# Performance work log

Measured on AMD Instinct MI355X. Metric: run time of the kernel, lower is better.

Reference implementation:

```python
"""Hybrid streaming-encoder trunk: 4 interleaved layers with sandwich RMSNorm.

Even layers use a short gated convolution mixer (LFM2 style). Odd layers use a chunked
gMLP spatial-gating mixer. Every layer also has a 4-head cross-attention into 256 memory
tokens. Each layer's single combined input projection is partitioned into
[mixer paths | memory-attention queries | SiLU gate]. The mixer output and the memory
read are concatenated, multiplied by SiLU(gate), passed through one output projection,
post-normed, and added to the residual.

Inputs:  x (BATCH, SEQ, D_MODEL), mem (BATCH, 256, D_MODEL), plus the parameters.
Output:  (BATCH, SEQ, D_MODEL)
"""
import jax, jax.numpy as jnp
from jax import lax

D_MODEL = 4096
BATCH = 1
SEQ = 16384
DEPTH = 4

N_MIXERS = 2
N_MEM = 256
MIX_WIDTH = D_MODEL
MEM_HEADS = 4
MEM_WIDTH = MIX_WIDTH // 4
MEM_HEAD_DIM = MEM_WIDTH // MEM_HEADS
BRANCH_WIDTH = MIX_WIDTH - MEM_WIDTH
CONV_WIDTH = 3
GMLP_BLOCK = 128
GMLP_GROUPS = 8
GMLP_GROUP_DIM = BRANCH_WIDTH // GMLP_GROUPS
CONV_IN_WIDTH = 3 * BRANCH_WIDTH + MEM_WIDTH + MIX_WIDTH
GMLP_IN_WIDTH = 2 * BRANCH_WIDTH + MEM_WIDTH + MIX_WIDTH
N_CONV_LAYERS = (DEPTH + 1) // 2
N_GMLP_LAYERS = DEPTH // 2
RMS_EPS = 1e-6
LN_EPS = 1e-5


def rms_norm(x, g):
    xf = x.astype(jnp.float32)
    y = xf * lax.rsqrt(jnp.mean(xf * xf, axis=-1, keepdims=True) + RMS_EPS)
    return (y * g.astype(jnp.float32)).astype(x.dtype)


def layer_norm(x, g, b):
    xf = x.astype(jnp.float32)
    mu = jnp.mean(xf, axis=-1, keepdims=True)
    xc = xf - mu
    y = xc * lax.rsqrt(jnp.mean(xc * xc, axis=-1, keepdims=True) + LN_EPS)
    return (y * g.astype(jnp.float32) + b.astype(jnp.float32)).astype(x.dtype)


def memory_attention(q, mem, mem_g, w_kv):
    b, s, _ = q.shape
    m = mem.shape[1]
    kv = rms_norm(mem, mem_g) @ w_kv
    k, v = jnp.split(kv, 2, axis=-1)
    q = q.reshape(b, s, MEM_HEADS, MEM_HEAD_DIM)
    k = k.reshape(b, m, MEM_HEADS, MEM_HEAD_DIM)
    v = v.reshape(b, m, MEM_HEADS, MEM_HEAD_DIM)
    scores = jnp.einsum('bshd,bmhd->bhsm', q, k).astype(jnp.float32) * (MEM_HEAD_DIM ** -0.5)
    p = jax.nn.softmax(scores, axis=-1).astype(v.dtype)
    o = jnp.einsum('bhsm,bmhd->bshd', p, v)
    return o.reshape(b, s, MEM_WIDTH)


def causal_short_conv(h, w):
    s = h.shape[1]
    hp = jnp.pad(h, ((0, 0), (CONV_WIDTH - 1, 0), (0, 0)))
    out = hp[:, 0:s] * w[0]
    for k in range(1, CONV_WIDTH):
        out = out + hp[:, k:k + s] * w[k]
    return out


def conv_branch(paths, w_conv):
    b_gate, c_gate, h = jnp.split(paths, 3, axis=-1)
    return b_gate * causal_short_conv(c_gate * h, w_conv)


def gmlp_branch(paths, ln_g, ln_b, w_s, b_s):
    z = jax.nn.gelu(paths)
    u, v = jnp.split(z, 2, axis=-1)
    v = layer_norm(v, ln_g, ln_b)
    b, s, _ = v.shape
    n_blocks = s // GMLP_BLOCK
    v = v.reshape(b, n_blocks, GMLP_BLOCK, GMLP_GROUPS, GMLP_GROUP_DIM)
    mask = jnp.tril(jnp.ones((GMLP_BLOCK, GMLP_BLOCK), dtype=bool))
    w = jnp.where(mask[None], w_s, jnp.zeros_like(w_s))
    f = jnp.einsum('gts,bnsgd->bntgd', w, v) + jnp.transpose(b_s)[None, None, :, :, None]
    return u * f.reshape(b, s, BRANCH_WIDTH)


def setup_inputs(seed: int = 0) -> dict:
    key = jax.random.key(seed)
    ks = jax.random.split(key, 16)
    f32 = jnp.float32
    x = jax.random.normal(ks[0], (BATCH, SEQ, D_MODEL), f32)
    mem = jax.random.normal(ks[1], (BATCH, N_MEM, D_MODEL), f32)
    pre_norm_g = 1.0 + 0.1 * jax.random.normal(ks[2], (DEPTH, D_MODEL), f32)
    post_norm_g = 1.0 + 0.1 * jax.random.normal(ks[3], (DEPTH, D_MODEL), f32)
    mem_norm_g = 1.0 + 0.1 * jax.random.normal(ks[4], (DEPTH, D_MODEL), f32)
    w_mem_kv = jax.random.normal(ks[5], (DEPTH, D_MODEL, 2 * MEM_WIDTH), f32) * D_MODEL ** -0.5
    w_out = jax.random.normal(ks[6], (DEPTH, MIX_WIDTH, D_MODEL), f32) * MIX_WIDTH ** -0.5
    conv_w_in = jax.random.normal(ks[7], (N_CONV_LAYERS, D_MODEL, CONV_IN_WIDTH), f32) * D_MODEL ** -0.5
    conv_w = jax.random.normal(ks[8], (N_CONV_LAYERS, CONV_WIDTH, BRANCH_WIDTH), f32) * CONV_WIDTH ** -0.5
    gmlp_w_in = jax.random.normal(ks[9], (N_GMLP_LAYERS, D_MODEL, GMLP_IN_WIDTH), f32) * D_MODEL ** -0.5
    gmlp_ln_g = 1.0 + 0.1 * jax.random.normal(ks[10], (N_GMLP_LAYERS, BRANCH_WIDTH), f32)
    gmlp_ln_b = 0.02 * jax.random.normal(ks[11], (N_GMLP_LAYERS, BRANCH_WIDTH), f32)
    gmlp_w_s = jax.random.normal(ks[12], (N_GMLP_LAYERS, GMLP_GROUPS, GMLP_BLOCK, GMLP_BLOCK), f32) * GMLP_BLOCK ** -0.5
    gmlp_b_s = 1.0 + 0.1 * jax.random.normal(ks[13], (N_GMLP_LAYERS, GMLP_GROUPS, GMLP_BLOCK), f32)
    return {"x": x, "mem": mem, "pre_norm_g": pre_norm_g, "post_norm_g": post_norm_g,
            "mem_norm_g": mem_norm_g, "w_mem_kv": w_mem_kv, "w_out": w_out,
            "conv_w_in": conv_w_in, "conv_w": conv_w, "gmlp_w_in": gmlp_w_in,
            "gmlp_ln_g": gmlp_ln_g, "gmlp_ln_b": gmlp_ln_b, "gmlp_w_s": gmlp_w_s,
            "gmlp_b_s": gmlp_b_s}


def reference(x, mem, pre_norm_g, post_norm_g, mem_norm_g, w_mem_kv, w_out,
              conv_w_in, conv_w, gmlp_w_in, gmlp_ln_g, gmlp_ln_b, gmlp_w_s, gmlp_b_s):
    for i in range(DEPTH):
        h = rms_norm(x, pre_norm_g[i])
        j = i // N_MIXERS
        if i % N_MIXERS == 0:
            proj = h @ conv_w_in[j]
            paths, q, z = jnp.split(proj, [3 * BRANCH_WIDTH, 3 * BRANCH_WIDTH + MEM_WIDTH], axis=-1)
            branch = conv_branch(paths, conv_w[j])
        else:
            proj = h @ gmlp_w_in[j]
            paths, q, z = jnp.split(proj, [2 * BRANCH_WIDTH, 2 * BRANCH_WIDTH + MEM_WIDTH], axis=-1)
            branch = gmlp_branch(paths, gmlp_ln_g[j], gmlp_ln_b[j], gmlp_w_s[j], gmlp_b_s[j])
        mem_out = memory_attention(q, mem, mem_norm_g[i], w_mem_kv[i])
        y = jnp.concatenate([branch, mem_out], axis=-1) * jax.nn.silu(z)
        y = y @ w_out[i]
        x = x + rms_norm(y, post_norm_g[i])
    return x
```

## Files before the change

### kernel.hip

```cpp
#include <hip/hip_runtime.h>
#include <cstdio>
#include <cstdint>
namespace pg8 {
#define PG8_LAS __attribute__((address_space(3)))
typedef unsigned short bf16_t;
typedef short bf16x8 __attribute__((ext_vector_type(8)));
typedef float f32x4 __attribute__((ext_vector_type(4)));
typedef unsigned u32x4 __attribute__((ext_vector_type(4)));
constexpr int BM = 256, BK = 64, HALF = 128, HTB = HALF * BK * 2  , STAGE_BYTES = 8 * HTB, NXCD = 8, WGM = 8;

__host__ __device__ __forceinline__ int lds_byte(int r, int c) { const int st = (r >> 4) * 2 + (c >> 5), rr = r & 15, cc = c & 31, ob = rr * 64 + cc * 2; return st * 1024 + (ob ^ (((ob >> 9) & 1) << 5)); }
__host__ __device__ __forceinline__ void stage_rc(int b, int& R, int& C) { const int st = b / 1024, sb = b % 1024, swz = sb ^ (((sb >> 9) & 1) << 5); R = (st >> 1) * 16 + swz / 64; C = (st & 1) * 32 + (swz % 64) / 2; }
__host__ __device__ __forceinline__ int perm32(int rho) { const int n = rho >> 4, i = rho & 15; return 8 * (i >> 2) + 4 * n + (i & 3); }

struct Unit { int pm, pn; };
struct Gemm { const bf16_t* A; const bf16_t* Bt; int M, N, K; };

struct StaticOrder {
    int nM, nN, nwg, G, c;
    __host__ __device__ void init(int M, int N, int G_, int c_) { nM = M / BM; nN = N / BM; nwg = nM * nN; G = G_; c = c_; }
    __host__ __device__ bool next(int i, Unit& u) const {
        const long L = (long)i * G + c; if (L >= nwg) return false;
        int wgid = (int)L; { const int q = nwg / NXCD, r = nwg % NXCD, xcd = wgid % NXCD, off = wgid / NXCD; wgid = (xcd < r ? xcd * (q + 1) : r * (q + 1) + (xcd - r) * q) + off; }
        const int nig = WGM * nN, gid = wgid / nig, fm = gid * WGM, gsz = (nM - fm) < WGM ? (nM - fm) : WGM;
        u.pm = fm + ((wgid % nig) % gsz); u.pn = (wgid % nig) / gsz; return true;
    }
    __device__ __forceinline__ void a_ready(const Unit&) const {}
    __device__ __forceinline__ void done(const Unit&) const {}
};


__device__ __forceinline__ unsigned cvt_pk_bf16(float lo, float hi) { unsigned r; asm("v_cvt_pk_bf16_f32 %0, %1, %2" : "=v"(r) : "v"(lo), "v"(hi)); return r; }
__device__ __forceinline__ float silu_f(float z) { return z * __builtin_amdgcn_rcpf(1.0f + __builtin_amdgcn_exp2f(-1.44269504f * z)); }
__device__ __forceinline__ float gelu_f(float x) { const float u = x * (0.7978845608f + 0.0356774081f * x * x); return x * __builtin_amdgcn_rcpf(1.0f + __builtin_amdgcn_exp2f(-2.88539008f * u)); }
__device__ __forceinline__ unsigned short f2bf1(float f) { unsigned u = __builtin_bit_cast(unsigned, f); return (unsigned short)((u + 0x7fffu + ((u >> 16) & 1u)) >> 16); }

struct EpiProj {
    static constexpr bool PERM = false, AFTER_DRAIN = false;
    bf16_t* base; float* vst; int gm;
    static constexpr size_t OFF_A2 = (size_t)48 << 20, OFF_Q = (size_t)96 << 20, OFF_SZ = (size_t)112 << 20;
    __device__ __forceinline__ void operator()(const f32x4 (&acc)[2][2][4][2], const Unit& u, int wr, int wc, int fr, int fq) const {
        asm volatile("" : "+v"(fr), "+v"(fq));
        const int pn = u.pn; int kind, p;
// ... 96 lines not shown
#define PG8_WAIT_L(n) asm volatile("s_waitcnt lgkmcnt(" #n ")" ::: "memory")
#define PG8_BAR __builtin_amdgcn_s_barrier()
#define PG8_SCHED __builtin_amdgcn_sched_barrier(0)
    Unit cur, nxt; int ui = 0;
    if (!S.next(0, cur)) return;
    f32x4 acc[2][2][4][2];
#pragma unroll
    for (int a = 0; a < 2; ++a)
#pragma unroll
        for (int b = 0; b < 2; ++b)
#pragma unroll
            for (int m = 0; m < 4; ++m)
#pragma unroll
                for (int n = 0; n < 2; ++n) acc[a][b][m][n] = (f32x4){0.f, 0.f, 0.f, 0.f};
    bf16x8 At[4][2], B0[2][2], B1[2][2];
    const char* cA = (const char*)g.A + (size_t)cur.pm * tstep; const char* cB = (const char*)g.Bt + (size_t)cur.pn * tstep;
    S.a_ready(cur);
    if constexpr (SP2) {
        PG8_STAGE(PG8_SB(0, 0), cB, voffB); PG8_STAGE(PG8_SB(0, 1), cB + hstep, voffB); PG8_STAGE(PG8_SA(0, 0), cA, voffA); PG8_STAGE(PG8_SA(0, 1), cA + hstep, voffA);
        if (wr == 1) PG8_BAR;
        PG8_WAIT_V(2); PG8_BAR;
        PG8_STAGE(PG8_SB(1, 0), cB + kstep, voffB); PG8_STAGE(PG8_SA(1, 0), cA + kstep, voffA); PG8_STAGE(PG8_SB(1, 1), cB + hstep + kstep, voffB);
        PG8_WAIT_V(6); PG8_BAR;
    } else {
        PG8_STAGE(PG8_SB(0, 0), cB, voffB); PG8_STAGE(PG8_SA(0, 0), cA, voffA); PG8_STAGE(PG8_SB(0, 1), cB + hstep, voffB); PG8_STAGE(PG8_SA(0, 1), cA + hstep, voffA);
        if (wr == 1) PG8_BAR;
        PG8_WAIT_V(4); PG8_BAR;
        PG8_STAGE(PG8_SB(1, 0), cB + kstep, voffB); PG8_STAGE(PG8_SA(1, 0), cA + kstep, voffA); PG8_STAGE(PG8_SB(1, 1), cB + hstep + kstep, voffB);
        PG8_WAIT_V(6); PG8_BAR;
    }
    for (;;) {
        const bool has_next = S.next(ui + 1, nxt);
        const char* nA = has_next ? (const char*)g.A + (size_t)nxt.pm * tstep : cA; const char* nB = has_next ? (const char*)g.Bt + (size_t)nxt.pn * tstep : cB;
        for (int t = 0; t < nt; t += 2) {
            const bool last = (t == nt - 2);
            const char* a1 = cA + (size_t)(t + 1) * kstep;
            const char* a2 = last ? nA : cA + (size_t)(t + 2) * kstep; const char* b2 = last ? nB : cB + (size_t)(t + 2) * kstep;
            const char* a3 = a2 + kstep; const char* b3 = b2 + kstep;
            if (last && has_next) S.a_ready(nxt);
            if constexpr (SP2) {
            PG8_LDB(B0, 0, 0); PG8_LDB(B1, 0, 1); PG8_SCHED; PG8_LDA(At, 0, 0); PG8_STAGE(PG8_SA(1, 1), a1 + hstep, voffA);
            PG8_WAIT_V(8); PG8_WAIT_L(0); PG8_BAR; PG8_MMA(0, 0, At, B0); PG8_MMA(0, 1, At, B1); PG8_BAR; PG8_SCHED;
            PG8_LDA(At, 0, 1); PG8_STAGE(PG8_SB(0, 0), b2, voffB); PG8_STAGE(PG8_SB(0, 1), b2 + hstep, voffB); PG8_STAGE(PG8_SA(0, 0), a2, voffA);
            PG8_WAIT_V(8); PG8_WAIT_L(0); PG8_BAR; PG8_MMA(1, 0, At, B0); PG8_MMA(1, 1, At, B1); PG8_BAR; PG8_SCHED;
            PG8_LDB(B0, 1, 0); PG8_LDB(B1, 1, 1); PG8_SCHED; PG8_LDA(At, 1, 0); PG8_STAGE(PG8_SA(0, 1), a2 + hstep, voffA);
            PG8_WAIT_V(8); PG8_WAIT_L(0); PG8_BAR; PG8_MMA(0, 0, At, B0); PG8_MMA(0, 1, At, B1); PG8_BAR; PG8_SCHED;
            PG8_LDA(At, 1, 1); PG8_STAGE(PG8_SB(1, 0), b3, voffB); PG8_STAGE(PG8_SB(1, 1), b3 + hstep, voffB); PG8_STAGE(PG8_SA(1, 0), a3, voffA);
            PG8_WAIT_V(8); PG8_WAIT_L(0); PG8_BAR; PG8_MMA(1, 0, At, B0); PG8_MMA(1, 1, At, B1); PG8_BAR; PG8_SCHED;
// ... 61 lines not shown
#ifndef REP_P1
#define REP_P1 1
#endif
#ifndef REP_P2
#define REP_P2 1
#endif
#ifndef REP_P3
#define REP_P3 1
#endif
#ifndef REP_KV
#define REP_KV 1
#endif
#ifndef REP_BAR
#define REP_BAR 1
#endif
#ifndef DRY_P4
#define DRY_P4 0
#endif

constexpr size_t MiB = 1u << 20;
constexpr size_t WS_CTL = 0, CTL_ZERO_BYTES = 1 * MiB;
constexpr size_t WS_WIN = 2 * MiB;
constexpr size_t WIN_OFF0 = 0, WIN_OFF1 = 112 * MiB, WIN_OFF2 = 200 * MiB, WIN_OFF3 = 312 * MiB;
constexpr size_t WS_WOUT = WS_WIN + 400 * MiB;
constexpr size_t WS_WKV = WS_WOUT + 128 * MiB;
constexpr size_t WS_MEMB = WS_WKV + 64 * MiB;
constexpr size_t WS_KV = WS_MEMB + 2 * MiB;
constexpr size_t WS_XB = WS_KV + 4 * MiB;
constexpr size_t WS_A1 = WS_XB + 128 * MiB;
constexpr size_t WS_A2 = WS_A1 + 96 * MiB;
constexpr size_t WS_Q = WS_A2 + 96 * MiB;
constexpr size_t WS_SZ = WS_Q + 32 * MiB;
// ... 107 lines not shown
    if (pn < 40) return 6144 + 256 * (pn - 36) + 128 * bj + 32 * wc;
    return 10240 + 256 * (pn - 40) + 128 * bj + 32 * wc; }
__device__ __forceinline__ void cvt_item(const float* W, int N, int src32, const float* gk, bf16* WT, int slot0, int k0, LAS float* scr, int lane) {
#pragma unroll 8
    for (int i = 0; i < 32; ++i) { const int kk = 2 * i + (lane >> 5); scr[kk * 33 + (lane & 31)] = W[(size_t)(k0 + kk) * N + src32 + (lane & 31)]; }
    const int c = lane & 7;
    f32x4 g0 = (f32x4){1.f, 1.f, 1.f, 1.f}, g1 = g0;
    if (gk) { g0 = *(const f32x4*)(gk + k0 + 8 * c); g1 = *(const f32x4*)(gk + k0 + 8 * c + 4); }
    LDS_WAIT(); asm volatile("" ::: "memory");
#pragma unroll
    for (int j = 0; j < 4; ++j) { const int n = (lane >> 3) + 8 * j; const LAS float* s = scr + (8 * c) * 33 + pg8::perm32(n);
        v4u o; o.x = pk2(s[0 * 33] * g0[0], s[1 * 33] * g0[1]); o.y = pk2(s[2 * 33] * g0[2], s[3 * 33] * g0[3]); o.z = pk2(s[4 * 33] * g1[0], s[5 * 33] * g1[1]); o.w = pk2(s[6 * 33] * g1[2], s[7 * 33] * g1[3]);
        *(v4u*)(WT + (size_t)(slot0 + n) * DM + k0 + 8 * c) = o; }
    LDS_WAIT(); asm volatile("" ::: "memory");
}
__device__ __forceinline__ void row_to_bf16(const float* xr, bf16* orow  , bf16* nrow, int lane) {
    f32x4 v[16]; float ss = 0.f;
#pragma unroll
    for (int i = 0; i < 8; ++i) { const int col = 512 * i + 8 * lane; const f32x4 a = *(const f32x4*)(xr + col), b = *(const f32x4*)(xr + col + 4); v[2 * i] = a; v[2 * i + 1] = b;
        ss += (a[0] * a[0] + a[1] * a[1]) + (a[2] * a[2] + a[3] * a[3]) + (b[0] * b[0] + b[1] * b[1]) + (b[2] * b[2] + b[3] * b[3]); }
    ss = wave_sum(ss);
    const float rs = 1.0f / sqrtf(ss * (1.0f / DM) + RMS_EPS);
#pragma unroll
    for (int i = 0; i < 8; ++i) { const int col = 512 * i + 8 * lane; const f32x4 a = v[2 * i], b = v[2 * i + 1];
        if (orow) { v4u o; o.x = pk2(a[0], a[1]); o.y = pk2(a[2], a[3]); o.z = pk2(b[0], b[1]); o.w = pk2(b[2], b[3]); *(v4u*)(orow + col) = o; }
        v4u n; n.x = pk2(a[0] * rs, a[1] * rs); n.y = pk2(a[2] * rs, a[3] * rs); n.z = pk2(b[0] * rs, b[1] * rs); n.w = pk2(b[2] * rs, b[3] * rs); *(v4u*)(nrow + col) = n; }
}

struct Args { const float* in[14]; float* out; unsigned char* ws; int ph_lo, ph_hi; };

__device__ __forceinline__ void p0_convert(const Args& a, unsigned char* ws, LAS unsigned char* lds, int gw, int NGW, int wave, int lane) {
    LAS float* scr = (LAS float*)(lds + wave * 16384);
    const float* x = a.in[0]; const float* mem = a.in[1]; const float* pre_g = a.in[2]; const float* mem_g = a.in[4];
    const float* w_kv = a.in[5]; const float* w_out = a.in[6]; const float* conv_w_in = a.in[7]; const float* gmlp_w_in = a.in[9];
    constexpr int I_KV = 64 * (NKV / 32), I_OUT = 64 * (DM / 32), I_CONV = 64 * (NIN_CONV / 32), I_GMLP = 64 * (NIN_GMLP / 32);
    constexpr int NITEMS = 4 * I_KV + 4 * I_OUT + 2 * I_CONV + 2 * I_GMLP;
    for (int it = gw; it < NITEMS; it += NGW) {
        int r = it; const float* W; const float* gk; bf16* WT; int N, ng, type;
        if (r < 4 * I_KV) { const int l = r / I_KV; r -= l * I_KV; W = w_kv + (size_t)l * DM * NKV; N = NKV; ng = NKV / 32; type = 2; gk = mem_g + l * DM; WT = (bf16*)(ws + WS_WKV) + (size_t)l * NKV * DM; }
        else { r -= 4 * I_KV;
            if (r < 4 * I_OUT) { const int l = r / I_OUT; r -= l * I_OUT; W = w_out + (size_t)l * DM * DM; N = DM; ng = DM / 32; type = 2; gk = nullptr; WT = (bf16*)(ws + WS_WOUT) + (size_t)l * DM * DM; }
            else { r -= 4 * I_OUT;
                if (r < 2 * I_CONV) { const int j = r / I_CONV; r -= j * I_CONV; W = conv_w_in + (size_t)j * DM * NIN_CONV; N = NIN_CONV; ng = NIN_CONV / 32; type = 0; gk = pre_g + (2 * j) * DM; WT = (bf16*)(ws + WS_WIN + (j ? WIN_OFF2 : WIN_OFF0)); }
                else { r -= 2 * I_CONV; const int j = r / I_GMLP; r -= j * I_GMLP; W = gmlp_w_in + (size_t)j * DM * NIN_GMLP; N = NIN_GMLP; ng = NIN_GMLP / 32; type = 1; gk = pre_g + (2 * j + 1) * DM; WT = (bf16*)(ws + WS_WIN + (j ? WIN_OFF3 : WIN_OFF1)); } } }
        const int kb = r / ng, gi = r - kb * ng;
        const int s32 = (type == 0) ? src32_conv(gi) : (type == 1) ? src32_gmlp(gi) : 32 * gi;
        cvt_item(W, N, s32, gk, WT, 32 * gi, 64 * kb, scr, lane);
    }
    for (int m = gw; m < SEQ; m += NGW) row_to_bf16(x + (size_t)m * DM, (bf16*)(ws + WS_XB) + (size_t)m * DM, (bf16*)(ws + WS_HN) + (size_t)m * DM, lane);
    for (int m = gw; m < NMEM; m += NGW) row_to_bf16(mem + (size_t)m * DM, nullptr, (bf16*)(ws + WS_MEMB) + (size_t)m * DM, lane);
}

constexpr int AT_LD = 264;
static_assert(256 * AT_LD * 2 <= MISC_OFF, "attention LDS map");
__device__ __forceinline__ void attn_stage(const bf16* src, size_t row_pitch, LAS unsigned char* lds, int tid) {
    v4u r[16];
#pragma unroll
    for (int it = 0; it < 16; ++it) { const int idx = it * 512 + tid; r[it] = *(const v4u*)(src + (size_t)(idx >> 5) * row_pitch + 8 * (idx & 31)); }
#pragma unroll
    for (int it = 0; it < 16; ++it) { const int idx = it * 512 + tid; *(LAS v4u*)(lds + (idx >> 5) * (AT_LD * 2) + 16 * (idx & 31)) = r[it]; }
}
__device__ __forceinline__ void attn_wg(const bf16* Q, const bf16* SZ, const bf16* Kl, const bf16* VTl, bf16* Y, int pb, int h, LAS unsigned char* lds, int tid) {
    const int lane = tid & 63, wave = __builtin_amdgcn_readfirstlane(tid >> 6), fr = lane & 15, fq = lane >> 4;
    const int t0 = 256 * pb + 32 * wave;
    attn_stage(Kl + HDIM * h, MEMW, lds, tid);
    const bf16* qp0 = Q + (size_t)(t0 + fr) * MEMW + HDIM * h + 8 * fq; const bf16* qp1 = qp0 + (size_t)16 * MEMW;
    bf16x8 qa = *(const bf16x8*)qp0, qb = *(const bf16x8*)qp1;
    __syncthreads();
    const LAS bf16* lrow = (const LAS bf16*)lds + (8 * (fr >> 2) + (fr & 3)) * AT_LD + 8 * fq;
    f32x4 s[2][16];
#pragma unroll
    for (int i = 0; i < 16; ++i) { s[0][i] = (f32x4){0.f, 0.f, 0.f, 0.f}; s[1][i] = s[0][i]; }
#pragma unroll 1
    for (int ks = 0; ks < 8; ++ks) {
        const int kn = (ks < 7) ? ks + 1 : 7; const bf16x8 qan = *(const bf16x8*)(qp0 + 32 * kn), qbn = *(const bf16x8*)(qp1 + 32 * kn);
// ... 29 lines not shown
        for (int tg = 0; tg < 2; ++tg) { o[tg][0] = (f32x4){0.f, 0.f, 0.f, 0.f}; o[tg][1] = o[tg][0]; }
#pragma unroll
        for (int ks2 = 0; ks2 < 8; ++ks2)
#pragma unroll
            for (int e = 0; e < 2; ++e) { const bf16x8 vf = *(const LAS bf16x8*)(lrow + (32 * db2 + 4 * e) * AT_LD + 32 * ks2);
                o[0][e] = __builtin_amdgcn_mfma_f32_16x16x32_bf16(vf, pf[0][ks2], o[0][e], 0, 0, 0); o[1][e] = __builtin_amdgcn_mfma_f32_16x16x32_bf16(vf, pf[1][ks2], o[1][e], 0, 0, 0); }
#pragma unroll
        for (int tg = 0; tg < 2; ++tg) { const size_t t = (size_t)(t0 + 16 * tg + fr); const int col = HDIM * h + 32 * db2 + 8 * fq; const float iv = inv[tg];
            const v4u z = *(const v4u*)(SZ + t * MEMW + col);
            v4u w; w.x = pk2(o[tg][0][0] * iv * bflo(z.x), o[tg][0][1] * iv * bfhi(z.x)); w.y = pk2(o[tg][0][2] * iv * bflo(z.y), o[tg][0][3] * iv * bfhi(z.y));
            w.z = pk2(o[tg][1][0] * iv * bflo(z.z), o[tg][1][1] * iv * bfhi(z.z)); w.w = pk2(o[tg][1][2] * iv * bflo(z.w), o[tg][1][3] * iv * bfhi(z.w));
            *(v4u*)(Y + t * DM + BRW + col) = w; } }
    __syncthreads();
}

__device__ __forceinline__ void conv_task(const bf16* GZ, const bf16* CH, const float* cw  , bf16* Y, int task, int lane) {
    const int rsx = task / 6, cs = task - rsx * 6; const int t0 = 32 * rsx, c = 512 * cs + 8 * lane;
    float w0[8], w1[8], w2[8], p2[8], p1[8];
    { const f32x4 a = *(const f32x4*)(cw + c), b = *(const f32x4*)(cw + c + 4), d = *(const f32x4*)(cw + BRW + c), e = *(const f32x4*)(cw + BRW + c + 4), f = *(const f32x4*)(cw + 2 * BRW + c), g = *(const f32x4*)(cw + 2 * BRW + c + 4);
#pragma unroll
      for (int i = 0; i < 4; ++i) { w0[i] = a[i]; w0[4 + i] = b[i]; w1[i] = d[i]; w1[4 + i] = e[i]; w2[i] = f[i]; w2[4 + i] = g[i]; } }
    if (t0 >= 2) { const v4u u2 = *(const v4u*)(CH + (size_t)(t0 - 2) * BRW + c), u1 = *(const v4u*)(CH + (size_t)(t0 - 1) * BRW + c);
        p2[0] = bflo(u2.x); p2[1] = bfhi(u2.x); p2[2] = bflo(u2.y); p2[3] = bfhi(u2.y); p2[4] = bflo(u2.z); p2[5] = bfhi(u2.z); p2[6] = bflo(u2.w); p2[7] = bfhi(u2.w);
        p1[0] = bflo(u1.x); p1[1] = bfhi(u1.x); p1[2] = bflo(u1.y); p1[3] = bfhi(u1.y); p1[4] = bflo(u1.z); p1[5] = bfhi(u1.z); p1[6] = bflo(u1.w); p1[7] = bfhi(u1.w); }
    else {
#pragma unroll
        for (int i = 0; i < 8; ++i) { p2[i] = 0.f; p1[i] = 0.f; } }
#pragma unroll 4
    for (int t = t0; t < t0 + 32; ++t) {
        const v4u uc = *(const v4u*)(CH + (size_t)t * BRW + c), ug = *(const v4u*)(GZ + (size_t)t * BRW + c);
        float cu[8], gz[8], o[8];
        cu[0] = bflo(uc.x); cu[1] = bfhi(uc.x); cu[2] = bflo(uc.y); cu[3] = bfhi(uc.y); cu[4] = bflo(uc.z); cu[5] = bfhi(uc.z); cu[6] = bflo(uc.w); cu[7] = bfhi(uc.w);
        gz[0] = bflo(ug.x); gz[1] = bfhi(ug.x); gz[2] = bflo(ug.y); gz[3] = bfhi(ug.y); gz[4] = bflo(ug.z); gz[5] = bfhi(ug.z); gz[6] = bflo(ug.w); gz[7] = bfhi(ug.w);
#pragma unroll
        for (int i = 0; i < 8; ++i) { o[i] = gz[i] * (w0[i] * p2[i] + w1[i] * p1[i] + w2[i] * cu[i]); p2[i] = p1[i]; p1[i] = cu[i]; }
        v4u w; w.x = pk2(o[0], o[1]); w.y = pk2(o[2], o[3]); w.z = pk2(o[4], o[5]); w.w = pk2(o[6], o[7]);
        *(v4u*)(Y + (size_t)t * DM + c) = w; }
}

constexpr int SP_LD = 136;
constexpr int SP_WL = 0, SP_VTL = 128 * SP_LD * 2, SP_MU = SP_VTL + 384 * SP_LD * 2, SP_RS = SP_MU + 512, SP_END = SP_RS + 512;
static_assert(SP_END <= MISC_OFF, "spatial LDS map");
__device__ __forceinline__ void spatial_unit(const bf16* VG, const bf16* UZ, const float* vst, const float* Wg, const float* bsg, const float* lng, const float* lnb, bf16* Y, int nb, int g, LAS unsigned char* lds, int tid) {
    LAS bf16* WL = (LAS bf16*)(lds + SP_WL); LAS bf16* VTL = (LAS bf16*)(lds + SP_VTL); LAS float* MU = (LAS float*)(lds + SP_MU); LAS float* RS = (LAS float*)(lds + SP_RS);
// ... 35 lines not shown
            for (int dp = 0; dp < 3; ++dp)
#pragma unroll
                for (int e = 0; e < 2; ++e) { const bf16x8 av = *(const LAS bf16x8*)(VTL + (d0w + 32 * dp + 8 * (fr >> 2) + 4 * e + (fr & 3)) * SP_LD + 32 * ks + 8 * fq);
                    acc[i][dp][e] = __builtin_amdgcn_mfma_f32_16x16x32_bf16(av, bw, acc[i][dp][e], 0, 0, 0); } } }
#pragma unroll
    for (int i = 0; i < 4; ++i) { const int tb = th ? ((i == 0) ? 1 : (i == 1) ? 2 : (i == 2) ? 5 : 6) : ((i == 0) ? 0 : (i == 1) ? 3 : (i == 2) ? 4 : 7);
        const int tl = 16 * tb + fr; const float bs = bsg[tl]; const size_t row = (size_t)(128 * nb + tl);
#pragma unroll
        for (int dp = 0; dp < 3; ++dp) { const int d = 384 * g + d0w + 32 * dp + 8 * fq; const v4u u = *(const v4u*)(UZ + row * BRW + d);
            const f32x4 f0 = acc[i][dp][0] + bs, f1 = acc[i][dp][1] + bs;
            v4u w; w.x = pk2(bflo(u.x) * f0[0], bfhi(u.x) * f0[1]); w.y = pk2(bflo(u.y) * f0[2], bfhi(u.y) * f0[3]); w.z = pk2(bflo(u.z) * f1[0], bfhi(u.z) * f1[1]); w.w = pk2(bflo(u.w) * f1[2], bfhi(u.w) * f1[3]);
            *(v4u*)(Y + row * DM + d) = w; } }
    __syncthreads();
}

__device__ __forceinline__ void p4_rows(const bf16* YO, const float* yss, const float* gpost, bf16* XB, bf16* HN, float* out, bool last, int gw, int NGW, int lane) {
    for (int m = gw; m < SEQ; m += NGW) {
        const float tot = wave_sum(yss[(size_t)m * 64 + lane]); const float rsy = 1.0f / sqrtf(tot * (1.0f / DM) + RMS_EPS);
        float ss = 0.f; float xn[8][8];
#pragma unroll
        for (int i = 0; i < 8; ++i) { const int col = 512 * i + 8 * lane;
            const v4u yo = *(const v4u*)(YO + (size_t)m * DM + col), xb = *(const v4u*)(XB + (size_t)m * DM + col); const f32x4 g0 = *(const f32x4*)(gpost + col), g1 = *(const f32x4*)(gpost + col + 4);
            xn[i][0] = bflo(xb.x) + bflo(yo.x) * rsy * g0[0]; xn[i][1] = bfhi(xb.x) + bfhi(yo.x) * rsy * g0[1]; xn[i][2] = bflo(xb.y) + bflo(yo.y) * rsy * g0[2]; xn[i][3] = bfhi(xb.y) + bfhi(yo.y) * rsy * g0[3];
            xn[i][4] = bflo(xb.z) + bflo(yo.z) * rsy * g1[0]; xn[i][5] = bfhi(xb.z) + bfhi(yo.z) * rsy * g1[1]; xn[i][6] = bflo(xb.w) + bflo(yo.w) * rsy * g1[2]; xn[i][7] = bfhi(xb.w) + bfhi(yo.w) * rsy * g1[3];
#pragma unroll
            for (int e = 0; e < 8; ++e) ss += xn[i][e] * xn[i][e];
            if (last) { *(f32x4*)(out + (size_t)m * DM + col) = (f32x4){xn[i][0], xn[i][1], xn[i][2], xn[i][3]}; *(f32x4*)(out + (size_t)m * DM + col + 4) = (f32x4){xn[i][4], xn[i][5], xn[i][6], xn[i][7]}; }
            else { v4u w; w.x = pk2(xn[i][0], xn[i][1]); w.y = pk2(xn[i][2], xn[i][3]); w.z = pk2(xn[i][4], xn[i][5]); w.w = pk2(xn[i][6], xn[i][7]); *(v4u*)(XB + (size_t)m * DM + col) = w; } }
        if (!last) { ss = wave_sum(ss); const float rs = 1.0f / sqrtf(ss * (1.0f / DM) + RMS_EPS);
#pragma unroll
            for (int i = 0; i < 8; ++i) { const int col = 512 * i + 8 * lane;
                v4u w; w.x = pk2(xn[i][0] * rs, xn[i][1] * rs); w.y = pk2(xn[i][2] * rs, xn[i][3] * rs); w.z = pk2(xn[i][4] * rs, xn[i][5] * rs); w.w = pk2(xn[i][6] * rs, xn[i][7] * rs); *(v4u*)(HN + (size_t)m * DM + col) = w; } }
    }
}

__global__ void __launch_bounds__(NWAVES * 64, 2) mk_fwd(Args args) {
    extern __shared__ __attribute__((aligned(16))) unsigned char lds_raw[];
    LAS unsigned char* lds = (LAS unsigned char*)lds_raw;
    const int G = gridDim.x, NGW = G * NWAVES;
    unsigned char* ws = args.ws;
    const int lo = args.ph_lo, hi = args.ph_hi;
    if (threadIdx.x < 32) ((LAS unsigned*)(lds + MISC_OFF))[threadIdx.x] = 0u;
    __syncthreads();
    XcdBarrier bar; bar.bar = (unsigned*)(ws + WS_CTL) + CW_BAR; bar.x = 0; bar.st = (volatile LAS unsigned*)(lds + MISC_OFF);
    if (hi - lo > 1) bar = xcd_barrier_post((unsigned*)(ws + WS_CTL) + CW_BAR, (volatile LAS unsigned*)(lds + MISC_OFF));
#define IN(k) (lo <= (k) && (k) < hi)
#define OPAQUE_IDS() int tid_ = threadIdx.x; asm volatile("" : "+v"(tid_)); const int tid = tid_, lane = tid & 63, wave = __builtin_amdgcn_readfirstlane(tid >> 6); int bx_ = blockIdx.x; asm volatile("" : "+s"(bx_)); const int gw = bx_ * NWAVES + wave; (void)gw; (void)lane
#define SEAM(k) do { if (IN(k) && IN((k) + 1)) for (int rb_ = 0; rb_ < REP_BAR; ++rb_) xcd_barrier(bar); } while (0)

    bf16* const XB = (bf16*)(ws + WS_XB); bf16* const A1 = (bf16*)(ws + WS_A1); bf16* const A2 = (bf16*)(ws + WS_A2); bf16* const QB = (bf16*)(ws + WS_Q); bf16* const SZ = (bf16*)(ws + WS_SZ);
    bf16* const YB = (bf16*)(ws + WS_Y); bf16* const YO = (bf16*)(ws + WS_YO); bf16* const KVB = (bf16*)(ws + WS_KV);
    float* const VST = (float*)(ws + WS_VST); float* const YSS = (float*)(ws + WS_YSS); bf16* const HN = (bf16*)(ws + WS_HN);

    if (IN(0)) { for (int rep = 0; rep < REP_P0; ++rep) { OPAQUE_IDS(); p0_convert(args, ws, lds, gw, NGW, wave, lane); } }
    SEAM(0);
    if (IN(1)) for (int rep = 0; rep < REP_KV; ++rep) {
        pg8::Gemm g{(const bf16*)(ws + WS_MEMB), (const bf16*)(ws + WS_WKV), NMEM, DEPTH * NKV, DM}; pg8::StaticOrder S; S.init(NMEM, DEPTH * NKV, G, (int)blockIdx.x);
        pg8::EpiKV E{KVB};
        pg8::gemm_phase<pg8::EpiKV, pg8::StaticOrder, true, true>(lds, g, S, E);
    }
    SEAM(1);
    for (int L = 0; L < DEPTH; ++L) {
        const int k0 = 2 + 4 * L, gm = L & 1, jj = L >> 1;
        if (IN(k0)) for (int rep = 0; rep < REP_P1; ++rep) {
            const size_t woff = (L == 0) ? WIN_OFF0 : (L == 1) ? WIN_OFF1 : (L == 2) ? WIN_OFF2 : WIN_OFF3; const int nin = gm ? NIN_GMLP : NIN_CONV;
            pg8::Gemm g{HN, (const bf16*)(ws + WS_WIN + woff), SEQ, nin, DM}; pg8::StaticOrder S; S.init(SEQ, nin, G, (int)blockIdx.x);
            pg8::EpiProj E{A1, VST, gm};
            pg8::gemm_phase<pg8::EpiProj, pg8::StaticOrder, true, true>(lds, g, S, E);
        }
        SEAM(k0);
        if (IN(k0 + 1)) for (int rep = 0; rep < REP_P2; ++rep) { OPAQUE_IDS();
            const bf16* Kl = KVB + (size_t)L * (2 * 256 * 1024); const bf16* VTl = Kl + 256 * 1024;
            if (gm) {
                const float* ws_w = args.in[12] + (size_t)jj * 8 * 128 * 128; const float* bs = args.in[13] + (size_t)jj * 8 * 128; const float* lng = args.in[10] + (size_t)jj * BRW; const float* lnb = args.in[11] + (size_t)jj * BRW;
                for (int un = bx_; un < 1024; un += G) { const int nb = un >> 3, gg = un & 7;
                    spatial_unit(A2, A1, VST, ws_w + (size_t)gg * 128 * 128, bs + gg * 128, lng, lnb, YB, nb, gg, lds, tid); }
            } else {
                const float* cw = args.in[8] + (size_t)jj * 3 * BRW;
                for (int task = gw; task < 512 * 6; task += NGW) conv_task(A1, A2, cw, YB, task, lane);
            }
            for (int task = bx_; task < (SEQ / 256) * NHEAD; task += G) attn_wg(QB, SZ, Kl, VTl, YB, task >> 2, task & 3, lds, tid);
        }
        SEAM(k0 + 1);
        if (IN(k0 + 2)) for (int rep = 0; rep < REP_P3; ++rep) {
            pg8::Gemm g{YB, (const bf16*)(ws + WS_WOUT) + (size_t)L * DM * DM, SEQ, DM, DM}; pg8::StaticOrder S; S.init(SEQ, DM, G, (int)blockIdx.x);
            pg8::EpiOut E{YO, YSS};
            pg8::gemm_phase<pg8::EpiOut, pg8::StaticOrder, true, true>(lds, g, S, E);
        }
        SEAM(k0 + 2);
        if (IN(k0 + 3)) { OPAQUE_IDS(); p4_rows(YO, YSS, args.in[3] + (size_t)L * DM, XB, HN, args.out, L == DEPTH - 1, gw, NGW, lane); }
        if (L < DEPTH - 1) SEAM(k0 + 3);
    }
#undef IN
#undef SEAM
}

extern "C" void kernel_launch(void* const* d_in, const int* in_sizes, int n_in, void* d_out, int out_size, void* d_ws, size_t ws_size, hipStream_t stream) {
    static int grid = 0;
    if (grid == 0) {
        if (n_in != 14 || in_sizes[0] != SEQ * DM || out_size != SEQ * DM || ws_size < WS_END) { fprintf(stderr, "kernel_launch: unexpected shapes / workspace (n_in %d, in0 %d, out %d, ws %zu, need %zu); nothing launched\n", n_in, n_in > 0 ? in_sizes[0] : -1, out_size, ws_size, (size_t)WS_END); grid = -1; return; }
        int dev = 0, cus = 0, per_cu = 0;
        if (hipGetDevice(&dev) != hipSuccess || hipDeviceGetAttribute(&cus, hipDeviceAttributeMultiprocessorCount, dev) != hipSuccess) { grid = -1; return; }
        if (hipFuncSetAttribute((const void*)mk_fwd, hipFuncAttributeMaxDynamicSharedMemorySize, LDS_BYTES) != hipSuccess) { fprintf(stderr, "kernel_launch: hipFuncSetAttribute failed\n"); grid = -1; return; }
        if (hipOccupancyMaxActiveBlocksPerMultiprocessor(&per_cu, (const void*)mk_fwd, NWAVES * 64, LDS_BYTES) != hipSuccess || per_cu < 1) { fprintf(stderr, "kernel_launch: occupancy query says %d\n", per_cu); }
        (void)hipGetLastError();
        grid = cus;
// ... 14 lines not shown
```

Before: 8.632 ms.

## Replace grid-wide seams with per-team barriers and drop bf16 residual copy

Replaces most grid-wide barriers between phases with team barriers over groups of 4 workgroups that own a 256-row slab, and assigns conv, gMLP, attention and post-norm work by team so each team only waits on its own rows. The separate bf16 residual buffer is removed: the residual is rebuilt from the normalized HN buffer times a stored per-row RMS, which saves one full-size read and write per layer but adds rounding error from reconstructing x out of bf16 normalized values. It also restructures attention staging address math and shrinks conv row chunks. The risk is correctness if the GEMM tile ownership does not match team rows, since the projection GEMMs still use a global static order, and a grid barrier per layer is kept by default.

```diff
diff --git a/kernel.hip b/kernel.hip
--- a/kernel.hip
+++ b/kernel.hip
@@ -27,6 +27,12 @@
     }
     __device__ __forceinline__ void a_ready(const Unit&) const {}
     __device__ __forceinline__ void done(const Unit&) const {}
+    __device__ __forceinline__ int apm(const Unit& u) const { return u.pm; }
+    __device__ __forceinline__ int bpn(const Unit& u) const { return u.pn; }
+};
+struct FakeOrder : StaticOrder {
+    __device__ __forceinline__ int apm(const Unit&) const { return 0; }
+    __device__ __forceinline__ int bpn(const Unit&) const { return 0; }
 };
 
 
@@ -153,7 +159,7 @@
 #pragma unroll
                 for (int n = 0; n < 2; ++n) acc[a][b][m][n] = (f32x4){0.f, 0.f, 0.f, 0.f};
     bf16x8 At[4][2], B0[2][2], B1[2][2];
-    const char* cA = (const char*)g.A + (size_t)cur.pm * tstep; const char* cB = (const char*)g.Bt + (size_t)cur.pn * tstep;
+    const char* cA = (const char*)g.A + (size_t)S.apm(cur) * tstep; const char* cB = (const char*)g.Bt + (size_t)S.bpn(cur) * tstep;
     S.a_ready(cur);
     if constexpr (SP2) {
         PG8_STAGE(PG8_SB(0, 0), cB, voffB); PG8_STAGE(PG8_SB(0, 1), cB + hstep, voffB); PG8_STAGE(PG8_SA(0, 0), cA, voffA); PG8_STAGE(PG8_SA(0, 1), cA + hstep, voffA);
@@ -170,7 +176,7 @@
     }
     for (;;) {
         const bool has_next = S.next(ui + 1, nxt);
-        const char* nA = has_next ? (const char*)g.A + (size_t)nxt.pm * tstep : cA; const char* nB = has_next ? (const char*)g.Bt + (size_t)nxt.pn * tstep : cB;
+        const char* nA = has_next ? (const char*)g.A + (size_t)S.apm(nxt) * tstep : cA; const char* nB = has_next ? (const char*)g.Bt + (size_t)S.bpn(nxt) * tstep : cB;
         for (int t = 0; t < nt; t += 2) {
             const bool last = (t == nt - 2);
             const char* a1 = cA + (size_t)(t + 1) * kstep;
@@ -262,8 +268,20 @@
 #ifndef REP_BAR
 #define REP_BAR 1
 #endif
-#ifndef DRY_P4
-#define DRY_P4 0
+#ifndef GP_ALIGN
+#define GP_ALIGN true
+#endif
+#ifndef GP_SP2
+#define GP_SP2 true
+#endif
+#ifndef FAKE_P3
+#define FAKE_P3 0
+#endif
+#ifndef REP_SYNC
+#define REP_SYNC 0
+#endif
+#ifndef GRID_PER_LAYER
+#define GRID_PER_LAYER 1
 #endif
 
 constexpr size_t MiB = 1u << 20;
@@ -401,16 +419,16 @@
         *(v4u*)(WT + (size_t)(slot0 + n) * DM + k0 + 8 * c) = o; }
     LDS_WAIT(); asm volatile("" ::: "memory");
 }
-__device__ __forceinline__ void row_to_bf16(const float* xr, bf16* orow  , bf16* nrow, int lane) {
+__device__ __forceinline__ void row_to_bf16(const float* xr, float* rms_out  , bf16* nrow, int lane) {
     f32x4 v[16]; float ss = 0.f;
 #pragma unroll
     for (int i = 0; i < 8; ++i) { const int col = 512 * i + 8 * lane; const f32x4 a = *(const f32x4*)(xr + col), b = *(const f32x4*)(xr + col + 4); v[2 * i] = a; v[2 * i + 1] = b;
         ss += (a[0] * a[0] + a[1] * a[1]) + (a[2] * a[2] + a[3] * a[3]) + (b[0] * b[0] + b[1] * b[1]) + (b[2] * b[2] + b[3] * b[3]); }
     ss = wave_sum(ss);
-    const float rs = 1.0f / sqrtf(ss * (1.0f / DM) + RMS_EPS);
+    const float rms = sqrtf(ss * (1.0f / DM) + RMS_EPS), rs = 1.0f / rms;
+    if (rms_out && lane == 0) *rms_out = rms;
 #pragma unroll
     for (int i = 0; i < 8; ++i) { const int col = 512 * i + 8 * lane; const f32x4 a = v[2 * i], b = v[2 * i + 1];
-        if (orow) { v4u o; o.x = pk2(a[0], a[1]); o.y = pk2(a[2], a[3]); o.z = pk2(b[0], b[1]); o.w = pk2(b[2], b[3]); *(v4u*)(orow + col) = o; }
         v4u n; n.x = pk2(a[0] * rs, a[1] * rs); n.y = pk2(a[2] * rs, a[3] * rs); n.z = pk2(b[0] * rs, b[1] * rs); n.w = pk2(b[2] * rs, b[3] * rs); *(v4u*)(nrow + col) = n; }
 }
 
@@ -434,18 +452,21 @@
         const int s32 = (type == 0) ? src32_conv(gi) : (type == 1) ? src32_gmlp(gi) : 32 * gi;
         cvt_item(W, N, s32, gk, WT, 32 * gi, 64 * kb, scr, lane);
     }
-    for (int m = gw; m < SEQ; m += NGW) row_to_bf16(x + (size_t)m * DM, (bf16*)(ws + WS_XB) + (size_t)m * DM, (bf16*)(ws + WS_HN) + (size_t)m * DM, lane);
+    for (int m = gw; m < SEQ; m += NGW) row_to_bf16(x + (size_t)m * DM, (float*)(ws + WS_RSTD) + m, (bf16*)(ws + WS_HN) + (size_t)m * DM, lane);
     for (int m = gw; m < NMEM; m += NGW) row_to_bf16(mem + (size_t)m * DM, nullptr, (bf16*)(ws + WS_MEMB) + (size_t)m * DM, lane);
 }
 
 constexpr int AT_LD = 264;
 static_assert(256 * AT_LD * 2 <= MISC_OFF, "attention LDS map");
-__device__ __forceinline__ void attn_stage(const bf16* src, size_t row_pitch, LAS unsigned char* lds, int tid) {
+__device__ __forceinline__ void attn_stage(const bf16* src, size_t row_pitch, LAS unsigned char* lds, int tid_in) {
+    int tid = tid_in; asm volatile("" : "+v"(tid));
+    const bf16* g = src + (size_t)(tid >> 5) * row_pitch + 8 * (tid & 31);
+    LAS unsigned char* l = lds + (tid >> 5) * (AT_LD * 2) + 16 * (tid & 31);
     v4u r[16];
 #pragma unroll
-    for (int it = 0; it < 16; ++it) { const int idx = it * 512 + tid; r[it] = *(const v4u*)(src + (size_t)(idx >> 5) * row_pitch + 8 * (idx & 31)); }
-#pragma unroll
-    for (int it = 0; it < 16; ++it) { const int idx = it * 512 + tid; *(LAS v4u*)(lds + (idx >> 5) * (AT_LD * 2) + 16 * (idx & 31)) = r[it]; }
+    for (int it = 0; it < 16; ++it) r[it] = *(const v4u*)(g + (size_t)(16 * it) * row_pitch);
+#pragma unroll
+    for (int it = 0; it < 16; ++it) *(LAS v4u*)(l + it * (16 * AT_LD * 2)) = r[it];
 }
 __device__ __forceinline__ void attn_wg(const bf16* Q, const bf16* SZ, const bf16* Kl, const bf16* VTl, bf16* Y, int pb, int h, LAS unsigned char* lds, int tid) {
     const int lane = tid & 63, wave = __builtin_amdgcn_readfirstlane(tid >> 6), fr = lane & 15, fq = lane >> 4;
@@ -505,8 +526,9 @@
     __syncthreads();
 }
 
-__device__ __forceinline__ void conv_task(const bf16* GZ, const bf16* CH, const float* cw  , bf16* Y, int task, int lane) {
-    const int rsx = task / 6, cs = task - rsx * 6; const int t0 = 32 * rsx, c = 512 * cs + 8 * lane;
+constexpr int CONV_ROWS = 16;
+__device__ __forceinline__ void conv_rows(const bf16* GZ, const bf16* CH, const float* cw  , bf16* Y, int t0, int cs, int lane) {
+    const int c = 512 * cs + 8 * lane;
     float w0[8], w1[8], w2[8], p2[8], p1[8];
     { const f32x4 a = *(const f32x4*)(cw + c), b = *(const f32x4*)(cw + c + 4), d = *(const f32x4*)(cw + BRW + c), e = *(const f32x4*)(cw + BRW + c + 4), f = *(const f32x4*)(cw + 2 * BRW + c), g = *(const f32x4*)(cw + 2 * BRW + c + 4);
 #pragma unroll
@@ -518,7 +540,7 @@
 #pragma unroll
         for (int i = 0; i < 8; ++i) { p2[i] = 0.f; p1[i] = 0.f; } }
 #pragma unroll 4
-    for (int t = t0; t < t0 + 32; ++t) {
+    for (int t = t0; t < t0 + CONV_ROWS; ++t) {
         const v4u uc = *(const v4u*)(CH + (size_t)t * BRW + c), ug = *(const v4u*)(GZ + (size_t)t * BRW + c);
         float cu[8], gz[8], o[8];
         cu[0] = bflo(uc.x); cu[1] = bfhi(uc.x); cu[2] = bflo(uc.y); cu[3] = bfhi(uc.y); cu[4] = bflo(uc.z); cu[5] = bfhi(uc.z); cu[6] = bflo(uc.w); cu[7] = bfhi(uc.w);
@@ -584,24 +606,43 @@
     __syncthreads();
 }
 
-__device__ __forceinline__ void p4_rows(const bf16* YO, const float* yss, const float* gpost, bf16* XB, bf16* HN, float* out, bool last, int gw, int NGW, int lane) {
-    for (int m = gw; m < SEQ; m += NGW) {
-        const float tot = wave_sum(yss[(size_t)m * 64 + lane]); const float rsy = 1.0f / sqrtf(tot * (1.0f / DM) + RMS_EPS);
+__device__ __forceinline__ void p4_rows(const bf16* YO, const float* yss, const float* gpost, bf16* HN, float* rmsv, float* out, bool last, int m0, int nrows, int lane) {
+    for (int m = m0; m < m0 + nrows; ++m) {
+        const float tot = wave_sum(yss[(size_t)m * 64 + lane]); const float rsy = 1.0f / sqrtf(tot * (1.0f / DM) + RMS_EPS); const float rmo = rmsv[m];
         float ss = 0.f; float xn[8][8];
 #pragma unroll
         for (int i = 0; i < 8; ++i) { const int col = 512 * i + 8 * lane;
-            const v4u yo = *(const v4u*)(YO + (size_t)m * DM + col), xb = *(const v4u*)(XB + (size_t)m * DM + col); const f32x4 g0 = *(const f32x4*)(gpost + col), g1 = *(const f32x4*)(gpost + col + 4);
-            xn[i][0] = bflo(xb.x) + bflo(yo.x) * rsy * g0[0]; xn[i][1] = bfhi(xb.x) + bfhi(yo.x) * rsy * g0[1]; xn[i][2] = bflo(xb.y) + bflo(yo.y) * rsy * g0[2]; xn[i][3] = bfhi(xb.y) + bfhi(yo.y) * rsy * g0[3];
-            xn[i][4] = bflo(xb.z) + bflo(yo.z) * rsy * g1[0]; xn[i][5] = bfhi(xb.z) + bfhi(yo.z) * rsy * g1[1]; xn[i][6] = bflo(xb.w) + bflo(yo.w) * rsy * g1[2]; xn[i][7] = bfhi(xb.w) + bfhi(yo.w) * rsy * g1[3];
+            const v4u yo = *(const v4u*)(YO + (size_t)m * DM + col), hb = *(const v4u*)(HN + (size_t)m * DM + col); const f32x4 g0 = *(const f32x4*)(gpost + col) * rsy, g1 = *(const f32x4*)(gpost + col + 4) * rsy;
+            xn[i][0] = bflo(hb.x) * rmo + bflo(yo.x) * g0[0]; xn[i][1] = bfhi(hb.x) * rmo + bfhi(yo.x) * g0[1]; xn[i][2] = bflo(hb.y) * rmo + bflo(yo.y) * g0[2]; xn[i][3] = bfhi(hb.y) * rmo + bfhi(yo.y) * g0[3];
+            xn[i][4] = bflo(hb.z) * rmo + bflo(yo.z) * g1[0]; xn[i][5] = bfhi(hb.z) * rmo + bfhi(yo.z) * g1[1]; xn[i][6] = bflo(hb.w) * rmo + bflo(yo.w) * g1[2]; xn[i][7] = bfhi(hb.w) * rmo + bfhi(yo.w) * g1[3];
 #pragma unroll
             for (int e = 0; e < 8; ++e) ss += xn[i][e] * xn[i][e];
-            if (last) { *(f32x4*)(out + (size_t)m * DM + col) = (f32x4){xn[i][0], xn[i][1], xn[i][2], xn[i][3]}; *(f32x4*)(out + (size_t)m * DM + col + 4) = (f32x4){xn[i][4], xn[i][5], xn[i][6], xn[i][7]}; }
-            else { v4u w; w.x = pk2(xn[i][0], xn[i][1]); w.y = pk2(xn[i][2], xn[i][3]); w.z = pk2(xn[i][4], xn[i][5]); w.w = pk2(xn[i][6], xn[i][7]); *(v4u*)(XB + (size_t)m * DM + col) = w; } }
-        if (!last) { ss = wave_sum(ss); const float rs = 1.0f / sqrtf(ss * (1.0f / DM) + RMS_EPS);
+            if (last) { *(f32x4*)(out + (size_t)m * DM + col) = (f32x4){xn[i][0], xn[i][1], xn[i][2], xn[i][3]}; *(f32x4*)(out + (size_t)m * DM + col + 4) = (f32x4){xn[i][4], xn[i][5], xn[i][6], xn[i][7]}; } }
+        if (!last) { ss = wave_sum(ss); const float rmn = sqrtf(ss * (1.0f / DM) + RMS_EPS), rs = 1.0f / rmn;
+            if (lane == 0) rmsv[m] = rmn;
 #pragma unroll
             for (int i = 0; i < 8; ++i) { const int col = 512 * i + 8 * lane;
                 v4u w; w.x = pk2(xn[i][0] * rs, xn[i][1] * rs); w.y = pk2(xn[i][2] * rs, xn[i][3] * rs); w.z = pk2(xn[i][4] * rs, xn[i][5] * rs); w.w = pk2(xn[i][6] * rs, xn[i][7] * rs); *(v4u*)(HN + (size_t)m * DM + col) = w; } }
     }
+}
+
+constexpr int CW_TEAM = 8192;
+constexpr int CW_TMO = 64;
+__device__ __forceinline__ void team_barrier(unsigned* ctl, int tm, unsigned gen, int nbr) {
+    asm volatile("s_waitcnt vmcnt(0)" ::: "memory");
+    __syncthreads();
+    if (threadIdx.x == 0) {
+        __builtin_amdgcn_fence(__ATOMIC_RELEASE, "agent");
+        asm volatile("s_waitcnt vmcnt(0)" ::: "memory");
+        unsigned* mine = ctl + CW_TEAM + 64 * tm; unsigned* other = ctl + CW_TEAM + 64 * (nbr >= 0 ? nbr : tm);
+        (void)xb_add(mine, 1u);
+        const unsigned want = 4u * gen; unsigned sp = 0u;
+        while (xb_ld(mine) < want || xb_ld(other) < want) { __builtin_amdgcn_s_sleep(1);
+            if ((++sp & 255u) == 0u) { if (xb_ld(ctl + CW_TMO)) break; if (sp > XB_SPIN_CAP) { atomicAdd(ctl + CW_TMO, 1u); break; } } }
+        __builtin_amdgcn_fence(__ATOMIC_ACQUIRE, "agent");
+        asm volatile("s_waitcnt vmcnt(0)" ::: "memory");
+    }
+    __syncthreads();
 }
 
 __global__ void __launch_bounds__(NWAVES * 64, 2) mk_fwd(Args args) {
@@ -618,7 +659,7 @@
 #define OPAQUE_IDS() int tid_ = threadIdx.x; asm volatile("" : "+v"(tid_)); const int tid = tid_, lane = tid & 63, wave = __builtin_amdgcn_readfirstlane(tid >> 6); int bx_ = blockIdx.x; asm volatile("" : "+s"(bx_)); const int gw = bx_ * NWAVES + wave; (void)gw; (void)lane
 #define SEAM(k) do { if (IN(k) && IN((k) + 1)) for (int rb_ = 0; rb_ < REP_BAR; ++rb_) xcd_barrier(bar); } while (0)
 
-    bf16* const XB = (bf16*)(ws + WS_XB); bf16* const A1 = (bf16*)(ws + WS_A1); bf16* const A2 = (bf16*)(ws + WS_A2); bf16* const QB = (bf16*)(ws + WS_Q); bf16* const SZ = (bf16*)(ws + WS_SZ);
+    bf16* const A1 = (bf16*)(ws + WS_A1); bf16* const A2 = (bf16*)(ws + WS_A2); bf16* const QB = (bf16*)(ws + WS_Q); bf16* const SZ = (bf16*)(ws + WS_SZ);
     bf16* const YB = (bf16*)(ws + WS_Y); bf16* const YO = (bf16*)(ws + WS_YO); bf16* const KVB = (bf16*)(ws + WS_KV);
     float* const VST = (float*)(ws + WS_VST); float* const YSS = (float*)(ws + WS_YSS); bf16* const HN = (bf16*)(ws + WS_HN);
 
@@ -627,39 +668,44 @@
     if (IN(1)) for (int rep = 0; rep < REP_KV; ++rep) {
         pg8::Gemm g{(const bf16*)(ws + WS_MEMB), (const bf16*)(ws + WS_WKV), NMEM, DEPTH * NKV, DM}; pg8::StaticOrder S; S.init(NMEM, DEPTH * NKV, G, (int)blockIdx.x);
         pg8::EpiKV E{KVB};
-        pg8::gemm_phase<pg8::EpiKV, pg8::StaticOrder, true, true>(lds, g, S, E);
+        pg8::gemm_phase<pg8::EpiKV, pg8::StaticOrder, GP_ALIGN, GP_SP2>(lds, g, S, E);
     }
     SEAM(1);
+    unsigned* const ctl = (unsigned*)(ws + WS_CTL);
     for (int L = 0; L < DEPTH; ++L) {
         const int k0 = 2 + 4 * L, gm = L & 1, jj = L >> 1;
         if (IN(k0)) for (int rep = 0; rep < REP_P1; ++rep) {
             const size_t woff = (L == 0) ? WIN_OFF0 : (L == 1) ? WIN_OFF1 : (L == 2) ? WIN_OFF2 : WIN_OFF3; const int nin = gm ? NIN_GMLP : NIN_CONV;
             pg8::Gemm g{HN, (const bf16*)(ws + WS_WIN + woff), SEQ, nin, DM}; pg8::StaticOrder S; S.init(SEQ, nin, G, (int)blockIdx.x);
             pg8::EpiProj E{A1, VST, gm};
-            pg8::gemm_phase<pg8::EpiProj, pg8::StaticOrder, true, true>(lds, g, S, E);
+            pg8::gemm_phase<pg8::EpiProj, pg8::StaticOrder, GP_ALIGN, GP_SP2>(lds, g, S, E);
+            if (REP_SYNC && rep + 1 < REP_P1) xcd_barrier(bar);
         }
-        SEAM(k0);
-        if (IN(k0 + 1)) for (int rep = 0; rep < REP_P2; ++rep) { OPAQUE_IDS();
+        { OPAQUE_IDS(); const int tm = 8 * (bx_ & 7) + ((bx_ >> 3) & 7); team_barrier(ctl, tm, 4 * L + 1, (gm == 0 && tm > 0) ? tm - 1 : -1); }
+        if (IN(k0 + 1)) for (int rep = 0; rep < REP_P2; ++rep) { OPAQUE_IDS(); const int tm = 8 * (bx_ & 7) + ((bx_ >> 3) & 7), km = bx_ >> 6;
             const bf16* Kl = KVB + (size_t)L * (2 * 256 * 1024); const bf16* VTl = Kl + 256 * 1024;
             if (gm) {
                 const float* ws_w = args.in[12] + (size_t)jj * 8 * 128 * 128; const float* bs = args.in[13] + (size_t)jj * 8 * 128; const float* lng = args.in[10] + (size_t)jj * BRW; const float* lnb = args.in[11] + (size_t)jj * BRW;
-                for (int un = bx_; un < 1024; un += G) { const int nb = un >> 3, gg = un & 7;
+                for (int i = 0; i < 4; ++i) { const int un = 4 * km + i, nb = 2 * tm + (un >> 3), gg = un & 7;
                     spatial_unit(A2, A1, VST, ws_w + (size_t)gg * 128 * 128, bs + gg * 128, lng, lnb, YB, nb, gg, lds, tid); }
             } else {
                 const float* cw = args.in[8] + (size_t)jj * 3 * BRW;
-                for (int task = gw; task < 512 * 6; task += NGW) conv_task(A1, A2, cw, YB, task, lane);
+                for (int task = wave; task < (64 / CONV_ROWS) * 6; task += NWAVES) { const int rc = task / 6, cs = task - 6 * rc; conv_rows(A1, A2, cw, YB, 256 * tm + 64 * km + CONV_ROWS * rc, cs, lane); }
             }
-            for (int task = bx_; task < (SEQ / 256) * NHEAD; task += G) attn_wg(QB, SZ, Kl, VTl, YB, task >> 2, task & 3, lds, tid);
+            attn_wg(QB, SZ, Kl, VTl, YB, tm, km, lds, tid);
         }
-        SEAM(k0 + 1);
+        { OPAQUE_IDS(); const int tm = 8 * (bx_ & 7) + ((bx_ >> 3) & 7); team_barrier(ctl, tm, 4 * L + 2, -1); }
         if (IN(k0 + 2)) for (int rep = 0; rep < REP_P3; ++rep) {
             pg8::Gemm g{YB, (const bf16*)(ws + WS_WOUT) + (size_t)L * DM * DM, SEQ, DM, DM}; pg8::StaticOrder S; S.init(SEQ, DM, G, (int)blockIdx.x);
             pg8::EpiOut E{YO, YSS};
-            pg8::gemm_phase<pg8::EpiOut, pg8::StaticOrder, true, true>(lds, g, S, E);
+            if (FAKE_P3) { pg8::FakeOrder SF; SF.init(SEQ, DM, G, (int)blockIdx.x); pg8::gemm_phase<pg8::EpiOut, pg8::FakeOrder, GP_ALIGN, GP_SP2>(lds, g, SF, E); }
+            pg8::gemm_phase<pg8::EpiOut, pg8::StaticOrder, GP_ALIGN, GP_SP2>(lds, g, S, E);
+            if (REP_SYNC && rep + 1 < REP_P3) xcd_barrier(bar);
         }
-        SEAM(k0 + 2);
-        if (IN(k0 + 3)) { OPAQUE_IDS(); p4_rows(YO, YSS, args.in[3] + (size_t)L * DM, XB, HN, args.out, L == DEPTH - 1, gw, NGW, lane); }
-        if (L < DEPTH - 1) SEAM(k0 + 3);
+        { OPAQUE_IDS(); const int tm = 8 * (bx_ & 7) + ((bx_ >> 3) & 7); team_barrier(ctl, tm, 4 * L + 3, -1); }
+        if (IN(k0 + 3)) { OPAQUE_IDS(); const int tm = 8 * (bx_ & 7) + ((bx_ >> 3) & 7), km = bx_ >> 6;
+            p4_rows(YO, YSS, args.in[3] + (size_t)L * DM, HN, (float*)(ws + WS_RSTD), args.out, L == DEPTH - 1, 256 * tm + 64 * km + 8 * wave, 8, lane); }
+        if (L < DEPTH - 1) { OPAQUE_IDS(); const int tm = 8 * (bx_ & 7) + ((bx_ >> 3) & 7); team_barrier(ctl, tm, 4 * L + 4, -1); if (GRID_PER_LAYER) xcd_barrier(bar); }
     }
 #undef IN
 #undef SEAM
```

Result: no change. 8.482 ms (-1.7%).
